# Kernel optimization log

Measured on AMD Instinct MI355X. Metric: run time of the kernel, lower is better.

Reference implementation:

```python
"""Hybrid parallel-head-group backbone for a flow-matching generator over latent tokens.

Inputs:
  x     (BATCH, SEQ, D_MODEL)      noisy latent tokens on a flattened GRID_W-wide grid
  c     (BATCH, D_MODEL)           per-sample conditioning vector (timestep + pooled condition)
  ctx   (BATCH, CTX_LEN, D_MODEL)  context token sequence (un-noised prefix, no grid, no position)
  c_ctx (D_MODEL,)                 learned constant conditioning vector for context tokens
  per-layer weights stacked on a leading DEPTH axis.
Output:
  latent stream (BATCH, SEQ, D_MODEL) after DEPTH layers.

Each layer: adaLN-modulated input -> ONE combined input projection whose columns are
partitioned among three head groups (differential attention | short gated conv | 2-D Fourier)
-> concatenation -> ONE output projection -> gated DeepNorm post-LN residual; then a
squared-ReLU MLP with the same gated DeepNorm post-LN residual. Context tokens run through
the same weights (modulated by c_ctx) and read only context; latent tokens attend to all
context keys plus all latent keys in one softmax.
"""
import math
import jax, jax.numpy as jnp
from jax import lax

D_MODEL = 1024
BATCH = 2
SEQ = 16384
DEPTH = 4

GRID_W = 64
CTX_LEN = 256

N_ATT_HEADS = 4
ATT_HEAD_DIM = 64
ATT_V_DIM = 2 * ATT_HEAD_DIM
QK_WIDTH = N_ATT_HEADS * 2 * ATT_HEAD_DIM
ATT_WIDTH = N_ATT_HEADS * ATT_V_DIM
CONV_WIDTH = D_MODEL // 4
CONV_WIDTH_K = 3
FOURIER_WIDTH = D_MODEL // 4
FOURIER_GROUPS = 4
FOURIER_GROUP_DIM = FOURIER_WIDTH // FOURIER_GROUPS

MIX_WIDTH = ATT_WIDTH + CONV_WIDTH + FOURIER_WIDTH
IN_WIDTH = 2 * QK_WIDTH + ATT_WIDTH + 3 * CONV_WIDTH + FOURIER_WIDTH
SPLITS = (QK_WIDTH, 2 * QK_WIDTH, 2 * QK_WIDTH + ATT_WIDTH,
          2 * QK_WIDTH + ATT_WIDTH + CONV_WIDTH,
          2 * QK_WIDTH + ATT_WIDTH + 2 * CONV_WIDTH,
          2 * QK_WIDTH + ATT_WIDTH + 3 * CONV_WIDTH)

D_FF = 4 * D_MODEL
Q_BLOCK = 128
ROPE_BASE = 10000.0
LN_EPS = 1e-5
RMS_EPS = 1e-5
DEEPNORM_ALPHA = (2 * DEPTH) ** 0.25
DEEPNORM_BETA = (8 * DEPTH) ** -0.25


def layer_norm(x, g, b):
    xf = x.astype(jnp.float32)
    mu = jnp.mean(xf, axis=-1, keepdims=True)
    var = jnp.mean(jnp.square(xf - mu), axis=-1, keepdims=True)
    y = (xf - mu) * lax.rsqrt(var + LN_EPS)
    return (y * g.astype(jnp.float32) + b.astype(jnp.float32)).astype(x.dtype)


def rms_norm(x, w):
    xf = x.astype(jnp.float32)
    y = xf * lax.rsqrt(jnp.mean(jnp.square(xf), axis=-1, keepdims=True) + RMS_EPS)
    return (y * w.astype(jnp.float32)).astype(x.dtype)


def modulate(x, shift, scale):
    return x * (1.0 + scale) + shift


def axial_rope(x, rows, cols):
    half = ATT_HEAD_DIM // 2
    quarter = half // 2
    inv_freq = 1.0 / (ROPE_BASE ** (jnp.arange(0, half, 2, dtype=jnp.float32) / half))

    def rot(xa, pos):
        ang = pos.astype(jnp.float32)[:, None] * inv_freq[None, :]
        cos = jnp.cos(ang)[None, :, None, None, :].astype(xa.dtype)
        sin = jnp.sin(ang)[None, :, None, None, :].astype(xa.dtype)
        x1, x2 = xa[..., :quarter], xa[..., quarter:]
        return jnp.concatenate([x1 * cos - x2 * sin, x2 * cos + x1 * sin], axis=-1)

    return jnp.concatenate([rot(x[..., :half], rows), rot(x[..., half:], cols)], axis=-1)


def split_proj(p):
    B, L, _ = p.shape
    q, k, v, u, gb, gc, f = jnp.split(p, SPLITS, axis=-1)
    q = q.reshape(B, L, N_ATT_HEADS, 2, ATT_HEAD_DIM)
    k = k.reshape(B, L, N_ATT_HEADS, 2, ATT_HEAD_DIM)
    v = v.reshape(B, L, N_ATT_HEADS, ATT_V_DIM)
    return q, k, v, u, gb, gc, f


def diff_attention(q, k, v, lam):
    s = jnp.einsum('bqhpd,bkhpd->bhpqk', q, k).astype(jnp.float32) * (ATT_HEAD_DIM ** -0.5)
    p = jax.nn.softmax(s, axis=-1)
    a = p[:, :, 0] - lam * p[:, :, 1]
    return jnp.einsum('bhqk,bkhe->bqhe', a.astype(v.dtype), v)


def diff_attention_blocked(q, k, v, lam):
    B, L = q.shape[0], q.shape[1]
    nb = L // Q_BLOCK
    qb = q.reshape(B, nb, Q_BLOCK, N_ATT_HEADS, 2, ATT_HEAD_DIM).transpose(1, 0, 2, 3, 4, 5)
    out = lax.map(lambda qi: diff_attention(qi, k, v, lam), qb)
    return out.transpose(1, 0, 2, 3, 4).reshape(B, L, N_ATT_HEADS, ATT_V_DIM)


def diff_head_out(o, subln_w, lam_init):
    B, L = o.shape[0], o.shape[1]
    return (rms_norm(o, subln_w) * (1.0 - lam_init)).reshape(B, L, ATT_WIDTH)


def short_conv(u, gb, gc, w, b):
    z = gc * u
    y = lax.conv_general_dilated(z, w[:, None, :].astype(z.dtype), window_strides=(1,),
                                 padding=((1, 1),), dimension_numbers=('NWC', 'WIO', 'NWC'),
                                 feature_group_count=CONV_WIDTH)
    return gb * (y + b)


def fourier_mix(f):
    B, L, _ = f.shape
    fg = f.reshape(B, L, FOURIER_GROUPS, FOURIER_GROUP_DIM).astype(jnp.float32)
    F = jnp.fft.fftn(fg, axes=(1, 3), norm='ortho')
    return jnp.real(F).reshape(B, L, FOURIER_WIDTH).astype(f.dtype)


def squared_relu_mlp(h, w_up, w_down):
    return jnp.square(jax.nn.relu(h @ w_up)) @ w_down


def setup_inputs(seed: int = 0) -> dict:
    key = jax.random.key(seed)
    ks = jax.random.split(key, 20)
    f32 = jnp.float32
    D = D_MODEL
    x = jax.random.normal(ks[0], (BATCH, SEQ, D), f32)
    c = jax.random.normal(ks[1], (BATCH, D), f32)
    ctx = jax.random.normal(ks[2], (BATCH, CTX_LEN, D), f32)
    c_ctx = jax.random.normal(ks[3], (D,), f32)
    w_mod = jax.random.normal(ks[4], (DEPTH, D, 6 * D), f32) * D ** -0.5
    b_mod = jax.random.normal(ks[5], (DEPTH, 6 * D), f32) * 0.02
    col_scale = jnp.ones((IN_WIDTH,), f32).at[2 * QK_WIDTH:2 * QK_WIDTH + ATT_WIDTH].set(DEEPNORM_BETA)
    w_in = jax.random.normal(ks[6], (DEPTH, D, IN_WIDTH), f32) * D ** -0.5 * col_scale
    diff_lambda = jax.random.normal(ks[7], (DEPTH, 4, ATT_HEAD_DIM), f32) * 0.1
    subln_w = 1.0 + 0.02 * jax.random.normal(ks[8], (DEPTH, ATT_V_DIM), f32)
    conv_w = jax.random.normal(ks[9], (DEPTH, CONV_WIDTH_K, CONV_WIDTH), f32) * CONV_WIDTH_K ** -0.5
    conv_b = jax.random.normal(ks[10], (DEPTH, CONV_WIDTH), f32) * 0.02
    w_out = jax.random.normal(ks[11], (DEPTH, MIX_WIDTH, D), f32) * MIX_WIDTH ** -0.5 * DEEPNORM_BETA
    ln1_g = 1.0 + 0.02 * jax.random.normal(ks[12], (DEPTH, D), f32)
    ln1_b = 0.02 * jax.random.normal(ks[13], (DEPTH, D), f32)
    w_up = jax.random.normal(ks[14], (DEPTH, D, D_FF), f32) * D ** -0.5 * DEEPNORM_BETA
    w_down = jax.random.normal(ks[15], (DEPTH, D_FF, D), f32) * D_FF ** -0.5 * DEEPNORM_BETA
    ln2_g = 1.0 + 0.02 * jax.random.normal(ks[16], (DEPTH, D), f32)
    ln2_b = 0.02 * jax.random.normal(ks[17], (DEPTH, D), f32)
    return {"x": x, "c": c, "ctx": ctx, "c_ctx": c_ctx, "w_mod": w_mod, "b_mod": b_mod,
            "w_in": w_in, "diff_lambda": diff_lambda, "subln_w": subln_w, "conv_w": conv_w,
            "conv_b": conv_b, "w_out": w_out, "ln1_g": ln1_g, "ln1_b": ln1_b, "w_up": w_up,
            "w_down": w_down, "ln2_g": ln2_g, "ln2_b": ln2_b}


def reference(x, c, ctx, c_ctx, w_mod, b_mod, w_in, diff_lambda, subln_w, conv_w, conv_b,
              w_out, ln1_g, ln1_b, w_up, w_down, ln2_g, ln2_b):
    B, S, D = x.shape
    ROWS = S // GRID_W
    rows = jnp.repeat(jnp.arange(ROWS), GRID_W)
    cols = jnp.tile(jnp.arange(GRID_W), ROWS)
    silu_c = jax.nn.silu(c)
    silu_cc = jax.nn.silu(c_ctx)

    for l in range(DEPTH):
        last = l == DEPTH - 1
        mod_x = (silu_c @ w_mod[l] + b_mod[l])[:, None, :]
        mod_c = (silu_cc @ w_mod[l] + b_mod[l])[None, None, :]
        sh1, sc1, g1, sh2, sc2, g2 = jnp.split(mod_x, 6, axis=-1)
        csh1, csc1, cg1, csh2, csc2, cg2 = jnp.split(mod_c, 6, axis=-1)

        lam_init = 0.8 - 0.6 * math.exp(-0.3 * l)
        lam_p = diff_lambda[l].astype(jnp.float32)
        lam = (jnp.exp(jnp.sum(lam_p[0] * lam_p[1])) - jnp.exp(jnp.sum(lam_p[2] * lam_p[3]))
               + lam_init)

        px = modulate(x, sh1, sc1) @ w_in[l]
        pc = modulate(ctx, csh1, csc1) @ w_in[l]
        qx, kx, vx, ux, gbx, gcx, fx = split_proj(px)
        qc, kc, vc, uc, gbc, gcc, fc = split_proj(pc)
        qx = axial_rope(qx, rows, cols)
        kx = axial_rope(kx, rows, cols)
        k_all = jnp.concatenate([kc, kx], axis=1)
        v_all = jnp.concatenate([vc, vx], axis=1)

        ox = diff_attention_blocked(qx, k_all, v_all, lam)
        mix_x = jnp.concatenate([
            diff_head_out(ox, subln_w[l], lam_init),
            short_conv(ux, gbx, gcx, conv_w[l], conv_b[l]),
            fourier_mix(fx)], axis=-1) @ w_out[l]
        x = layer_norm(DEEPNORM_ALPHA * x + g1 * mix_x, ln1_g[l], ln1_b[l])

        x = layer_norm(DEEPNORM_ALPHA * x + g2 * squared_relu_mlp(modulate(x, sh2, sc2), w_up[l], w_down[l]),
                       ln2_g[l], ln2_b[l])

        if not last:
            oc = diff_attention(qc, kc, vc, lam)
            mix_c = jnp.concatenate([
                diff_head_out(oc, subln_w[l], lam_init),
                short_conv(uc, gbc, gcc, conv_w[l], conv_b[l]),
                fourier_mix(fc)], axis=-1) @ w_out[l]
            ctx = layer_norm(DEEPNORM_ALPHA * ctx + cg1 * mix_c, ln1_g[l], ln1_b[l])
            ctx = layer_norm(DEEPNORM_ALPHA * ctx + cg2 * squared_relu_mlp(modulate(ctx, csh2, csc2), w_up[l], w_down[l]),
                             ln2_g[l], ln2_b[l])
    return x
```

## Files before the change

### kernel.hip

```cpp
#include <hip/hip_runtime.h>
#include <hip/hip_cooperative_groups.h>
#include <cstdio>
#include <cstdint>
namespace cg = cooperative_groups;

constexpr int DM = 1024, NBATCH = 2, SEQ = 16384, DEPTH = 4, CTXL = 256;
constexpr int RPB = CTXL + SEQ;
constexpr int MROWS = NBATCH * RPB;
constexpr int NIN = 2560, DFF = 4096;
constexpr int C_Q = 0, C_K = 512, C_V = 1024, C_U = 1536, C_GB = 1792, C_GC = 2048, C_F = 2304;
constexpr float LN_EPS = 1e-5f, RMS_EPS = 1e-5f;
constexpr float DN_ALPHA = 1.681792830507429f;

constexpr size_t WS_WIN = 0;
constexpr size_t WS_WOUT = WS_WIN + (size_t)DEPTH * NIN * DM * 2;
constexpr size_t WS_WUP = WS_WOUT + (size_t)DEPTH * DM * DM * 2;
constexpr size_t WS_WDN = WS_WUP + (size_t)DEPTH * DFF * DM * 2;
constexpr size_t WS_SMALL = WS_WDN + (size_t)DEPTH * DM * DFF * 2;
constexpr size_t SM_MOD = 0;
constexpr size_t SM_ROPEC = SM_MOD + (size_t)DEPTH * 3 * 6144 * 4;
constexpr size_t SM_ROPES = SM_ROPEC + 256 * 16 * 4;
constexpr size_t SM_W0T = SM_ROPES + 256 * 16 * 4;
constexpr size_t SM_W1 = SM_W0T + 128 * 64 * 2;
constexpr size_t SM_W2 = SM_W1 + 256 * 256 * 2;
constexpr size_t SM_WC = SM_W2 + 128 * 256 * 2;
constexpr size_t SM_TW = SM_WC + 256 * 512 * 2;
constexpr size_t SM_END = SM_TW + 128 * 128 * 8;
static_assert(SM_END <= (2u << 20), "small region");
constexpr size_t WS_XC = WS_SMALL + (2u << 20);
constexpr size_t WS_H = WS_XC + (size_t)NBATCH * CTXL * DM * 4;
constexpr size_t WS_MIX = WS_H + (size_t)MROWS * DM * 2;
constexpr size_t WS_R = WS_MIX + (size_t)MROWS * DM * 2;
constexpr size_t R_P = 0, R_OATT = (size_t)MROWS * NIN * 2, R_ZR = R_OATT + (size_t)MROWS * DM * 2, R_ZI = R_ZR + (size_t)MROWS * 256 * 2;
static_assert(R_ZI + (size_t)MROWS * 256 * 2 <= (size_t)MROWS * DFF * 2, "overlay");
constexpr size_t WS_END = WS_R + (size_t)MROWS * DFF * 2;
static_assert(WS_END <= 536870912ull, "workspace");
constexpr size_t YP_PLANE = (size_t)NBATCH * 128 * 128 * 256 * 2;
static_assert(2 * YP_PLANE <= (size_t)MROWS * DM * 2, "Y' planes inside H");

struct Params {
    const float *x, *c, *ctx, *c_ctx, *w_mod, *b_mod, *w_in, *diff_lambda, *subln_w, *conv_w, *conv_b, *w_out, *ln1_g, *ln1_b, *w_up, *w_down, *ln2_g, *ln2_b;
    float* out; unsigned char* ws;
};

namespace pg8 {
#define PG8_LAS __attribute__((address_space(3)))
typedef unsigned short bf16_t;
typedef short bf16x8 __attribute__((ext_vector_type(8)));
typedef float f32x4 __attribute__((ext_vector_type(4)));
typedef unsigned u32x4 __attribute__((ext_vector_type(4)));
constexpr int BM = 256, BK = 64, HALF = 128, HTB = HALF * BK * 2  , STAGE_BYTES = 8 * HTB, NXCD = 8, WGM = 8;

__host__ __device__ __forceinline__ int lds_byte(int r, int c) { const int st = (r >> 4) * 2 + (c >> 5), rr = r & 15, cc = c & 31, ob = rr * 64 + cc * 2; return st * 1024 + (ob ^ (((ob >> 9) & 1) << 5)); }
__host__ __device__ __forceinline__ void stage_rc(int b, int& R, int& C) { const int st = b / 1024, sb = b % 1024, swz = sb ^ (((sb >> 9) & 1) << 5); R = (st >> 1) * 16 + swz / 64; C = (st & 1) * 32 + (swz % 64) / 2; }
__host__ __device__ __forceinline__ int perm32(int rho) { const int n = rho >> 4, i = rho & 15; return 8 * (i >> 2) + 4 * n + (i & 3); }

struct Unit { int pm, pn; };
struct Gemm { const bf16_t* A; const bf16_t* Bt; int M, N, K; };
// ... 2 lines not shown
    int nM, nN, nwg, G, c;
    __host__ __device__ void init(int M, int N, int G_, int c_) { nM = M / BM; nN = N / BM; nwg = nM * nN; G = G_; c = c_; }
    __host__ __device__ bool next(int i, Unit& u) const {
        const long L = (long)i * G + c; if (L >= nwg) return false;
        int wgid = (int)L; { const int q = nwg / NXCD, r = nwg % NXCD, xcd = wgid % NXCD, off = wgid / NXCD; wgid = (xcd < r ? xcd * (q + 1) : r * (q + 1) + (xcd - r) * q) + off; }
        const int nig = WGM * nN, gid = wgid / nig, fm = gid * WGM, gsz = (nM - fm) < WGM ? (nM - fm) : WGM;
        u.pm = fm + ((wgid % nig) % gsz); u.pn = (wgid % nig) / gsz; return true;
    }
    __device__ __forceinline__ void a_ready(const Unit&) const {}
    __device__ __forceinline__ void done(const Unit&) const {}
};

__device__ __forceinline__ unsigned cvt_pk_bf16(float lo, float hi) { unsigned r; asm volatile("v_cvt_pk_bf16_f32 %0, %1, %2" : "=v"(r) : "v"(lo), "v"(hi)); return r; }
typedef float f32x2 __attribute__((ext_vector_type(2)));
template <class Epi, class Sched, bool ALIGN_EPI = false, bool SP2 = false>
__device__ __forceinline__ void gemm_phase(PG8_LAS unsigned char* lds, const Gemm g, const Sched& S, const Epi& E) {
    int tid_ = threadIdx.x; asm volatile("" : "+v"(tid_));
    const int tid = tid_, wid = __builtin_amdgcn_readfirstlane(tid >> 6), lane = tid & 63, wr = wid >> 2, wc = wid & 3, fr = lane & 15, fq = lane >> 4;
    const int K = g.K, nt = K / BK;
    unsigned voffA[2], voffB[2];
#pragma unroll
    for (int i = 0; i < 2; ++i) { int R, C; stage_rc(tid * 16 + i * 8192, R, C); const int Rb = Epi::PERM ? ((R & ~31) + perm32(R & 31)) : R;
        voffA[i] = (unsigned)(R * K + C) * 2u; voffB[i] = (unsigned)(Rb * K + C) * 2u; }
    const size_t kstep = (size_t)(BK * 2);
    const size_t hstep = (size_t)HALF * K * 2;
    const size_t tstep = 2 * hstep;
    const unsigned ldsw = (unsigned)wid * 1024u;
    const int aoff = lds_byte(wr * 64 + fr, fq * 8), boff = lds_byte(wc * 32 + fr, fq * 8);
#define PG8_SA(b, h) (((b) * 2 + (h)) * HTB)
#define PG8_SB(b, h) ((4 + (b) * 2 + (h)) * HTB)
#define PG8_STAGE(bufoff, gbase, voff) do { _Pragma("unroll") for (int _i = 0; _i < 2; ++_i) \
        __builtin_amdgcn_global_load_lds((const unsigned*)((const char*)(gbase) + (voff)[_i]), (PG8_LAS unsigned*)(lds + (bufoff) + ldsw + _i * 8192), 16, 0, 0); } while (0)
// ... 101 lines not shown
}

typedef unsigned short bf16_t;
typedef short bf16x8 __attribute__((ext_vector_type(8)));
typedef short s16x4 __attribute__((ext_vector_type(4)));
typedef float f32x4 __attribute__((ext_vector_type(4)));
typedef float f32x2 __attribute__((ext_vector_type(2)));
typedef float f32x16 __attribute__((ext_vector_type(16)));
typedef unsigned u32x4 __attribute__((ext_vector_type(4)));
typedef unsigned u32x2 __attribute__((ext_vector_type(2)));
using pg8::cvt_pk_bf16;
__device__ __forceinline__ bf16_t f2bf(float f) { return (bf16_t)(cvt_pk_bf16(f, f) & 0xffffu); }
__device__ __forceinline__ float bf2f(unsigned v) { return __uint_as_float(v << 16); }
__device__ __forceinline__ float bflo(unsigned w) { return __uint_as_float(w << 16); }
__device__ __forceinline__ float bfhi(unsigned w) { return __uint_as_float(w & 0xffff0000u); }
__device__ __forceinline__ float wave_sum(float v) {
#pragma unroll
    for (int o = 1; o < 64; o <<= 1) v += __shfl_xor(v, o);
    return v;
}
__device__ __forceinline__ int crow(int r, int hi) { return (r & 3) + 8 * (r >> 2) + 4 * hi; }
__device__ __forceinline__ float* xrow2(float* out, unsigned char* ws, int m) {
    const int b = m / RPB, j = m - b * RPB;
    return j < CTXL ? (float*)(ws + WS_XC) + (size_t)(b * CTXL + j) * DM : out + ((size_t)b * SEQ + (j - CTXL)) * DM;
}
__device__ __forceinline__ const float* modvec2(const unsigned char* ws, int l, int m) {
    const int b = m / RPB, j = m - b * RPB; const int s = j < CTXL ? 2 : b;
    return (const float*)(ws + WS_SMALL + SM_MOD) + (size_t)(l * 3 + s) * 6144;
}
#define xrow(p, m) xrow2((p).out, (p).ws, (m))
#define modvec(p, l, m) modvec2((p).ws, (l), (m))

constexpr float QSCALE = 0.125f * 1.4426950408889634f;
// ... 63 lines not shown
                    for (int n = 0; n < 2; ++n) { f32x4 v = acc[ai][bj][m][n];
                        v[0] = fmaxf(v[0], 0.f); v[1] = fmaxf(v[1], 0.f); v[2] = fmaxf(v[2], 0.f); v[3] = fmaxf(v[3], 0.f); v = v * v;
                        u32x2 w; w.x = cvt_pk_bf16(v[0], v[1]); w.y = cvt_pk_bf16(v[2], v[3]); *(u32x2*)(rowp + bj * 128 + n * 16) = w; }
            }
    }
};

struct XOrder {
    pg8::StaticOrder S;
    __device__ __forceinline__ void init(int N, int G, int c) { S.init(NBATCH * SEQ, N, G, c); }
    __device__ __forceinline__ bool next(int i, pg8::Unit& u) const { if (!S.next(i, u)) return false; u.pm += 1 + (u.pm >= 64 ? 1 : 0); return true; }
    __device__ __forceinline__ void a_ready(const pg8::Unit&) const {}
    __device__ __forceinline__ void done(const pg8::Unit&) const {}
};
template <class F>
__device__ __forceinline__ void ctx_gemm(const bf16_t* A, int lda, const bf16_t* Bt, int K, int nct, unsigned char* lds, const F& epi) {
    int tid_ = threadIdx.x; asm volatile("" : "+v"(tid_));
    const int lane = tid_ & 63, wid = __builtin_amdgcn_readfirstlane(tid_ >> 6), r = lane & 31, h = lane >> 5, kq = wid & 3, tp = wid >> 2;
    float* red = (float*)lds;
    const int ntile = 16 * nct, Kq = K >> 2;
    for (int t = blockIdx.x; 2 * t < ntile; t += gridDim.x) {
        const int T = 2 * t + tp, rt = T & 15, ct = T >> 4;
        const int row0 = (rt >> 3) * RPB + (rt & 7) * 32;
        const bf16_t* ap = A + (size_t)(row0 + r) * lda + kq * Kq + 8 * h;
        const bf16_t* bp = Bt + (size_t)(32 * ct + r) * K + kq * Kq + 8 * h;
        f32x16 acc = {};
#pragma unroll 8
        for (int k = 0; k < Kq; k += 16) { const bf16x8 a = *(const bf16x8*)(ap + k), b = *(const bf16x8*)(bp + k); acc = __builtin_amdgcn_mfma_f32_32x32x16_bf16(a, b, acc, 0, 0, 0); }
        if (kq != 0) {
#pragma unroll
            for (int reg = 0; reg < 16; ++reg) red[((tp * 4 + kq) * 16 + reg) * 64 + lane] = acc[reg];
        }
// ... 83 lines not shown
}
template <int D0> __device__ __forceinline__ void pv_one(f32x16& od, int vb, bf16x8 pa0, bf16x8 pa1, bf16x8 pa2, bf16x8 pa3) {
  const s16x4 l0 = tr_read<v_rd_off(D0, 0, 0)>(vb), h0 = tr_read<v_rd_off(D0, 0, 1)>(vb), l1 = tr_read<v_rd_off(D0, 1, 0)>(vb), h1 = tr_read<v_rd_off(D0, 1, 1)>(vb);
  const s16x4 l2 = tr_read<v_rd_off(D0, 2, 0)>(vb), h2 = tr_read<v_rd_off(D0, 2, 1)>(vb), l3 = tr_read<v_rd_off(D0, 3, 0)>(vb), h3 = tr_read<v_rd_off(D0, 3, 1)>(vb);
  asm volatile("s_waitcnt lgkmcnt(0)" ::: "memory"); SBAR();
#define PK(L, H) (bf16x8){L[0], L[1], L[2], L[3], H[0], H[1], H[2], H[3]}
  od = __builtin_amdgcn_mfma_f32_32x32x16_bf16(pa0, PK(l0, h0), od, 0, 0, 0);
  od = __builtin_amdgcn_mfma_f32_32x32x16_bf16(pa1, PK(l1, h1), od, 0, 0, 0);
  od = __builtin_amdgcn_mfma_f32_32x32x16_bf16(pa2, PK(l2, h2), od, 0, 0, 0);
  od = __builtin_amdgcn_mfma_f32_32x32x16_bf16(pa3, PK(l3, h3), od, 0, 0, 0);
#undef PK
}
__device__ __forceinline__ void pv_d0(f32x16* o, int vb, bf16x8 pa0, bf16x8 pa1, bf16x8 pa2, bf16x8 pa3) {
  pv_one<0>(o[0], vb, pa0, pa1, pa2, pa3); pv_one<1>(o[1], vb, pa0, pa1, pa2, pa3); pv_one<2>(o[2], vb, pa0, pa1, pa2, pa3); pv_one<3>(o[3], vb, pa0, pa1, pa2, pa3);
}
__device__ __forceinline__ void attn_unit(const bf16_t* Qb, const bf16_t* Kh, const bf16_t* Vh, bf16_t* Ob, int seq, char* lds) {
  int tid_ = threadIdx.x; asm volatile("" : "+v"(tid_));
  const int tid = tid_, wid = tid >> 6, lane = tid & 63, r32 = lane & 31, hi = lane >> 5;
  char* V_lds = lds; char* K_lds = lds + 2 * SHM_V;
  float* ws = (float*)(lds + 2 * SHM_V + 2 * SHM_K) + wid * 64; float* li_l = ws; float* al_l = ws + 32;
  float m_reg = 0.f, l_reg = 0; f32x16 o[4] = {}; bf16x8 qr[4]; f32x16 negm = f32x16{}; asm volatile("" : "+v"(negm));
  const bf16_t* Qw = Qb + (long)(wid * QBLK + r32) * LDQ + hi * 8;
#pragma unroll
  for (int d0 = 0; d0 < 4; ++d0) qr[d0] = *reinterpret_cast<const bf16x8*>(Qw + d0 * 16);
  const int sr = tid >> 4, sc = (tid & 15) * 8, vst0 = v_st(sr, sc), vst1 = v_st(32 + sr, sc);
  const int kr = tid >> 3, kc = (tid & 7) * 8, kst = KSWZ(kr, kc * 2);
  const int vb0 = (int)(uintptr_t)V_lds + v_rd_base(lane);
  struct { bf16x8 vs0, vs1, ks0; } sr_[2];
#define SLOAD(i, k0) do { sr_[i].vs0 = *reinterpret_cast<const bf16x8*>(&Vh[(long)((k0) + sr) * LDK + sc]); sr_[i].vs1 = *reinterpret_cast<const bf16x8*>(&Vh[(long)((k0) + 32 + sr) * LDK + sc]); \
    sr_[i].ks0 = *reinterpret_cast<const bf16x8*>(&Kh[(long)((k0) + kr) * LDK + kc]); } while (0)
#define SWRITE(b, i) do { *(bf16x8*)(V_lds + (b) * SHM_V + vst0) = sr_[i].vs0; *(bf16x8*)(V_lds + (b) * SHM_V + vst1) = sr_[i].vs1; \
    *(bf16x8*)(K_lds + (b) * SHM_K + kst) = sr_[i].ks0; } while (0)
// ... 102 lines not shown
        for (int kk = 0; kk < 256; kk += 16) { const bf16x8 bf = ldB_strided(Zp + (size_t)(kk + 8 * h) * 256, 256);
#pragma unroll
            for (int mt = 0; mt < 8; ++mt) { const bf16x8 a = *(const bf16x8*)(WC + (32 * mt + r) * 512 + part * 256 + kk + 8 * h); acc[mt] = MFMA32(a, bf, acc[mt]); } } }
#pragma unroll
    for (int mt = 0; mt < 8; ++mt)
#pragma unroll
        for (int reg = 0; reg < 16; ++reg) { const int k = 32 * mt + crow(reg, h);
            MIX[(size_t)(b * RPB + k) * DM + 768 + 32 * cb + r] = f2bf(acc[mt][reg]); }
}

__device__ __forceinline__ void ln_mod_row(float* xr, const float* g, const float* bta, const float* sh, const float* sc, bf16_t* hrow, int lane, bool do_ln) {
    f32x4 v[4]; float s = 0.f;
#pragma unroll
    for (int j = 0; j < 4; ++j) { v[j] = *((const f32x4*)xr + lane + 64 * j); s += (v[j][0] + v[j][1]) + (v[j][2] + v[j][3]); }
    if (do_ln) {
        const float mean = wave_sum(s) * (1.f / DM); float s2 = 0.f;
#pragma unroll
        for (int j = 0; j < 4; ++j) { v[j] = v[j] - mean; s2 += (v[j][0] * v[j][0] + v[j][1] * v[j][1]) + (v[j][2] * v[j][2] + v[j][3] * v[j][3]); }
        const float rstd = 1.f / sqrtf(wave_sum(s2) * (1.f / DM) + LN_EPS);
#pragma unroll
        for (int j = 0; j < 4; ++j) { const f32x4 gg = *((const f32x4*)g + lane + 64 * j), bb = *((const f32x4*)bta + lane + 64 * j); v[j] = v[j] * rstd * gg + bb; }
    }
#pragma unroll
    for (int j = 0; j < 4; ++j) *((f32x4*)xr + lane + 64 * j) = v[j];
    if (sh) {
#pragma unroll
        for (int j = 0; j < 4; ++j) { const f32x4 a = *((const f32x4*)sh + lane + 64 * j), c = *((const f32x4*)sc + lane + 64 * j); const f32x4 y = v[j] * (c + 1.0f) + a;
            u32x2 w; w.x = cvt_pk_bf16(y[0], y[1]); w.y = cvt_pk_bf16(y[2], y[3]); *((u32x2*)hrow + lane + 64 * j) = w; }
    }
}
__device__ __forceinline__ void conv_row(const bf16_t* P, const float* cw, const float* cbias, bf16_t* MIX, int m, int lane) {
    const int j = m % RPB; const bool hp = !(j == 0 || j == CTXL), hn = !(j == CTXL - 1 || j == RPB - 1);
    const bf16_t* pr = P + (size_t)m * NIN + 4 * lane;
    const u32x2 u1 = *(const u32x2*)(pr + C_U), c1 = *(const u32x2*)(pr + C_GC), gb = *(const u32x2*)(pr + C_GB);
// ... 7 lines not shown
    const f32x4 gbf = (f32x4){bflo(gb.x), bfhi(gb.x), bflo(gb.y), bfhi(gb.y)};
    const f32x4 y = gbf * (w0 * z0 + w1 * z1 + w2 * z2 + bb);
    u32x2 w; w.x = cvt_pk_bf16(y[0], y[1]); w.y = cvt_pk_bf16(y[2], y[3]);
    *(u32x2*)(MIX + (size_t)m * DM + 512 + 4 * lane) = w;
}
__device__ __forceinline__ void combine_row(const bf16_t* OATT, const float* subw, float lam, float one_m_li, bf16_t* MIX, int m, int lane) {
    const int h = lane >> 4, li = lane & 15;
    const bf16_t* op = OATT + (size_t)m * DM + h * 256 + 8 * li;
    const u32x4 a = *(const u32x4*)op, b = *(const u32x4*)(op + 128);
    float o[8];
    o[0] = bflo(a.x) - lam * bflo(b.x); o[1] = bfhi(a.x) - lam * bfhi(b.x); o[2] = bflo(a.y) - lam * bflo(b.y); o[3] = bfhi(a.y) - lam * bfhi(b.y);
    o[4] = bflo(a.z) - lam * bflo(b.z); o[5] = bfhi(a.z) - lam * bfhi(b.z); o[6] = bflo(a.w) - lam * bflo(b.w); o[7] = bfhi(a.w) - lam * bfhi(b.w);
    float ss = 0.f;
#pragma unroll
    for (int i = 0; i < 8; ++i) ss += o[i] * o[i];
    ss += __shfl_xor(ss, 1); ss += __shfl_xor(ss, 2); ss += __shfl_xor(ss, 4); ss += __shfl_xor(ss, 8);
    const float rs = (1.f / sqrtf(ss * (1.f / 128.f) + RMS_EPS)) * one_m_li;
    const f32x4 w0 = *(const f32x4*)(subw + 8 * li), w1 = *(const f32x4*)(subw + 8 * li + 4);
    u32x4 w; w.x = cvt_pk_bf16(o[0] * rs * w0[0], o[1] * rs * w0[1]); w.y = cvt_pk_bf16(o[2] * rs * w0[2], o[3] * rs * w0[3]);
    w.z = cvt_pk_bf16(o[4] * rs * w1[0], o[5] * rs * w1[1]); w.w = cvt_pk_bf16(o[6] * rs * w1[2], o[7] * rs * w1[3]);
    *(u32x4*)(MIX + (size_t)m * DM + h * 128 + 8 * li) = w;
}

__device__ __forceinline__ void transpose_item(const float* W, int K, int N, bf16_t* WT, float* scr, int item, int lane) {
    const int nblk = N / 32, kb = item / nblk, nb = item % nblk, k0 = 64 * kb, n0 = 32 * nb;
#pragma unroll 8
    for (int i = 0; i < 32; ++i) { const int kk = 2 * i + (lane >> 5); scr[kk * 33 + (lane & 31)] = W[(size_t)(k0 + kk) * N + n0 + (lane & 31)]; }
    asm volatile("s_waitcnt lgkmcnt(0)" ::: "memory");
    const int c = lane & 7;
#pragma unroll
    for (int j = 0; j < 4; ++j) { const int n = (lane >> 3) + 8 * j; const float* s = scr + (8 * c) * 33 + n;
        u32x4 o; o.x = cvt_pk_bf16(s[0 * 33], s[1 * 33]); o.y = cvt_pk_bf16(s[2 * 33], s[3 * 33]); o.z = cvt_pk_bf16(s[4 * 33], s[5 * 33]); o.w = cvt_pk_bf16(s[6 * 33], s[7 * 33]);
        *(u32x4*)(WT + (size_t)(n0 + n) * K + k0 + 8 * c) = o; }
    asm volatile("s_waitcnt lgkmcnt(0)" ::: "memory");
}
__device__ __forceinline__ float siluf(float x) { return x / (1.f + expf(-x)); }

constexpr int LDS_BYTES = 131072 + 1024;
constexpr int REP_ATT = 1, REP_MIXB = 1, REP_CD = 1;
__global__ void __launch_bounds__(512, 2) mega_fwd(Params p) {
    extern __shared__ __attribute__((aligned(16))) unsigned char lds[];
    cg::grid_group grid = cg::this_grid();
    const int tid = threadIdx.x, lane = tid & 63, wid = __builtin_amdgcn_readfirstlane(tid >> 6);
    const int G = gridDim.x, gw = blockIdx.x * 8 + wid, NGW = G * 8;
    unsigned char* ws = p.ws;
    bf16_t* Wt_in = (bf16_t*)(ws + WS_WIN); bf16_t* Wt_out = (bf16_t*)(ws + WS_WOUT); bf16_t* Wt_up = (bf16_t*)(ws + WS_WUP); bf16_t* Wt_dn = (bf16_t*)(ws + WS_WDN);
    float* modv = (float*)(ws + WS_SMALL + SM_MOD); float* ropec = (float*)(ws + WS_SMALL + SM_ROPEC); float* ropes = (float*)(ws + WS_SMALL + SM_ROPES);
    bf16_t* W0T = (bf16_t*)(ws + WS_SMALL + SM_W0T); bf16_t* W1 = (bf16_t*)(ws + WS_SMALL + SM_W1); bf16_t* W2 = (bf16_t*)(ws + WS_SMALL + SM_W2); bf16_t* WC = (bf16_t*)(ws + WS_SMALL + SM_WC);
    f32x2* tw = (f32x2*)(ws + WS_SMALL + SM_TW);
    bf16_t* H = (bf16_t*)(ws + WS_H); bf16_t* MIX = (bf16_t*)(ws + WS_MIX);
    bf16_t* Pb = (bf16_t*)(ws + WS_R + R_P); bf16_t* OATT = (bf16_t*)(ws + WS_R + R_OATT); bf16_t* Zr = (bf16_t*)(ws + WS_R + R_ZR); bf16_t* Zi = (bf16_t*)(ws + WS_R + R_ZI);
    bf16_t* HID = (bf16_t*)(ws + WS_R);
    bf16_t* Ypr = (bf16_t*)(ws + WS_H); bf16_t* Ypi = (bf16_t*)(ws + WS_H + YP_PLANE);
    __attribute__((address_space(3))) unsigned char* lds3 = (__attribute__((address_space(3))) unsigned char*)lds;

    {
        float* scr = (float*)(lds + wid * 16384);
        constexpr int I_IN = (DM / 64) * (NIN / 32), I_OUT = (DM / 64) * (DM / 32), I_UP = (DM / 64) * (DFF / 32), I_DN = (DFF / 64) * (DM / 32), I_L = I_IN + I_OUT + I_UP + I_DN;
        for (int it = gw; it < DEPTH * I_L; it += NGW) {
            const int l = it / I_L; int r = it - l * I_L;
            if (r < I_IN) { transpose_item(p.w_in + (size_t)l * DM * NIN, DM, NIN, Wt_in + (size_t)l * NIN * DM, scr, r, lane); continue; } r -= I_IN;
            if (r < I_OUT) { transpose_item(p.w_out + (size_t)l * DM * DM, DM, DM, Wt_out + (size_t)l * DM * DM, scr, r, lane); continue; } r -= I_OUT;
            if (r < I_UP) { transpose_item(p.w_up + (size_t)l * DM * DFF, DM, DFF, Wt_up + (size_t)l * DFF * DM, scr, r, lane); continue; } r -= I_UP;
            transpose_item(p.w_down + (size_t)l * DFF * DM, DFF, DM, Wt_dn + (size_t)l * DM * DFF, scr, r, lane);
        }
        __syncthreads();
        float* sv = (float*)lds; float* red = (float*)(lds + 12288);
        for (int i = tid; i < 3 * DM; i += 512) { const int s = i >> 10, k = i & 1023; sv[i] = siluf(s < 2 ? p.c[s * DM + k] : p.c_ctx[k]); }
        __syncthreads();
        for (int task = blockIdx.x; task < DEPTH * 96; task += G) {
            const int l = task / 96, n = (task % 96) * 64 + lane;
// ... 26 lines not shown
            tw[i] = (f32x2){__builtin_amdgcn_cosf(fr), __builtin_amdgcn_sinf(fr)}; }
    }
    grid.sync();
    for (int m = gw; m < MROWS; m += NGW) {
        const int b = m / RPB, j = m - b * RPB;
        const float* src = j < CTXL ? p.ctx + (size_t)(b * CTXL + j) * DM : p.x + ((size_t)b * SEQ + (j - CTXL)) * DM;
        float* xr = xrow(p, m); const float* mv = modvec(p, 0, m);
        f32x4 v[4];
#pragma unroll
        for (int q = 0; q < 4; ++q) v[q] = *((const f32x4*)src + lane + 64 * q);
#pragma unroll
        for (int q = 0; q < 4; ++q) { *((f32x4*)xr + lane + 64 * q) = v[q];
            const f32x4 a = *((const f32x4*)mv + lane + 64 * q), c = *((const f32x4*)(mv + DM) + lane + 64 * q); const f32x4 y = v[q] * (c + 1.0f) + a;
            u32x2 w; w.x = cvt_pk_bf16(y[0], y[1]); w.y = cvt_pk_bf16(y[2], y[3]); *((u32x2*)(H + (size_t)m * DM) + lane + 64 * q) = w; }
    }
    grid.sync();

#define PHASE_IDS() int tid_ = threadIdx.x; asm volatile("" : "+v"(tid_)); const int lane = tid_ & 63, wid = __builtin_amdgcn_readfirstlane(tid_ >> 6); const int gw = blockIdx.x * 8 + wid; (void)lane; (void)gw
#pragma nounroll
    for (int l = 0; l < DEPTH; ++l) {
        { pg8::Gemm g{H, Wt_in + (size_t)l * NIN * DM, MROWS, NIN, DM}; XOrder S; S.init(NIN, G, (int)blockIdx.x);
          EpiIn E{Pb, ropec, ropes};
          pg8::gemm_phase<EpiIn, XOrder, true, true>(lds3, g, S, E);
          ctx_gemm(H, DM, Wt_in + (size_t)l * NIN * DM, DM, NIN / 32, lds, CEpiIn{Pb}); }
        grid.sync();
        {
            PHASE_IDS();
            for (int rep = 0; rep < REP_ATT; ++rep)
            for (int uidx = blockIdx.x; uidx < 1024 + 16; uidx += G) {
                int b, h, pm_, qrow0, seq;
                if (uidx < 1024) { const int w = uidx & 255, i = uidx >> 8; const int xg = w & 7, li = w >> 3; b = xg >> 2; h = xg & 3; pm_ = i >> 1; const int qb = (i & 1) * 32 + li;
                    qrow0 = b * RPB + CTXL + qb * 256; seq = RPB; }
                else { const int c = uidx - 1024; b = c >> 3; h = (c >> 1) & 3; pm_ = c & 1; qrow0 = b * RPB; seq = CTXL; }
                const size_t krow0 = (size_t)b * RPB;
                att::attn_unit(Pb + (size_t)qrow0 * NIN + C_Q + h * 128 + pm_ * 64, Pb + krow0 * NIN + C_K + h * 128 + pm_ * 64, Pb + krow0 * NIN + C_V + h * 128,
                               OATT + (size_t)qrow0 * DM + h * 256 + pm_ * 128, seq, (char*)lds);
            }
            const float* cw = p.conv_w + (size_t)l * 3 * 256; const float* cbv = p.conv_b + (size_t)l * 256;
            for (int rep = 0; rep < REP_MIXB; ++rep) {
            for (int m = gw; m < MROWS; m += NGW) conv_row(Pb, cw, cbv, MIX, m, lane);
            for (int t = gw; t < (MROWS / 32) * 4; t += NGW) four_stage0(Pb, W0T, Zr, Zi, t >> 2, t & 3, lane); }
        }
        grid.sync();
        for (int rep = 0; rep < REP_CD; ++rep) {
        {
            PHASE_IDS();
            for (int t = gw; t < NBATCH * 1024; t += NGW) four_stage1(Zr, Zi, W1, tw, Ypr, Ypi, t >> 10, t & 1023, lane);
            for (int t = gw; t < NBATCH * 8; t += NGW) four_ctx(Zr, Zi, WC, MIX, t >> 3, t & 7, lane);
            const float* lp = p.diff_lambda + (size_t)l * 256;
            const float s1 = wave_sum(lp[lane] * lp[64 + lane]), s2 = wave_sum(lp[128 + lane] * lp[192 + lane]);
            const float lam_init = 0.8f - 0.6f * expf(-0.3f * (float)l);
            const float lam = expf(s1) - expf(s2) + lam_init;
            const float* subw = p.subln_w + (size_t)l * 128;
            for (int m = gw; m < MROWS; m += NGW) combine_row(OATT, subw, lam, 1.f - lam_init, MIX, m, lane);
        }
        grid.sync();
        { PHASE_IDS(); for (int t = gw; t < NBATCH * 128 * 8; t += NGW) four_stage2(Ypr, Ypi, W2, MIX, t >> 10, (t >> 3) & 127, t & 7, lane); }
        grid.sync();
        }
        { pg8::Gemm g{MIX, Wt_out + (size_t)l * DM * DM, MROWS, DM, DM}; XOrder S; S.init(DM, G, (int)blockIdx.x);
          EpiRes E{p.out, p.ws, l, 2048};
          pg8::gemm_phase<EpiRes, XOrder, true, true>(lds3, g, S, E);
          if (l + 1 < DEPTH) ctx_gemm(MIX, DM, Wt_out + (size_t)l * DM * DM, DM, DM / 32, lds, CEpiRes{p.out, p.ws, l, 2048}); }
        grid.sync();
        { PHASE_IDS(); for (int m = gw; m < MROWS; m += NGW) { const float* mv = modvec(p, l, m);
            ln_mod_row(xrow(p, m), p.ln1_g + (size_t)l * DM, p.ln1_b + (size_t)l * DM, mv + 3072, mv + 4096, H + (size_t)m * DM, lane, true); } }
        grid.sync();
        { pg8::Gemm g{H, Wt_up + (size_t)l * DFF * DM, MROWS, DFF, DM}; XOrder S; S.init(DFF, G, (int)blockIdx.x);
          EpiUp E{HID};
          pg8::gemm_phase<EpiUp, XOrder, true, true>(lds3, g, S, E);
          if (l + 1 < DEPTH) ctx_gemm(H, DM, Wt_up + (size_t)l * DFF * DM, DM, DFF / 32, lds, CEpiUp{HID}); }
        grid.sync();
        { pg8::Gemm g{HID, Wt_dn + (size_t)l * DM * DFF, MROWS, DM, DFF}; XOrder S; S.init(DM, G, (int)blockIdx.x);
          EpiRes E{p.out, p.ws, l, 5120};
          pg8::gemm_phase<EpiRes, XOrder, true, true>(lds3, g, S, E);
          if (l + 1 < DEPTH) ctx_gemm(HID, DFF, Wt_dn + (size_t)l * DM * DFF, DFF, DM / 32, lds, CEpiRes{p.out, p.ws, l, 5120}); }
        grid.sync();
        { PHASE_IDS(); for (int m = gw; m < MROWS; m += NGW) { const bool more = (l + 1 < DEPTH); const float* mv = modvec(p, more ? l + 1 : l, m);
            ln_mod_row(xrow(p, m), p.ln2_g + (size_t)l * DM, p.ln2_b + (size_t)l * DM, more ? mv : nullptr, mv + DM, H + (size_t)m * DM, lane, true); } }
        if (l + 1 < DEPTH) grid.sync();
    }
}

extern "C" void kernel_launch(void* const* d_in, const int* in_sizes, int n_in, void* d_out, int out_size, void* d_ws, size_t ws_size, hipStream_t stream) {
    static int grid = 0;
    if (grid == 0) {
        if (n_in != 18 || out_size != NBATCH * SEQ * DM || ws_size < WS_END) { fprintf(stderr, "kernel_launch: unexpected shapes (n_in %d out %d ws %zu)\n", n_in, out_size, ws_size); grid = -1; return; }
        int dev = 0, cus = 0, per_cu = 0;
        hipGetDevice(&dev); hipDeviceGetAttribute(&cus, hipDeviceAttributeMultiprocessorCount, dev);
        if (hipFuncSetAttribute((const void*)mega_fwd, hipFuncAttributeMaxDynamicSharedMemorySize, LDS_BYTES) != hipSuccess) { fprintf(stderr, "kernel_launch: hipFuncSetAttribute failed\n"); grid = -1; return; }
        hipOccupancyMaxActiveBlocksPerMultiprocessor(&per_cu, (const void*)mega_fwd, 512, LDS_BYTES);
        (void)hipGetLastError();
        if (per_cu < 1) per_cu = 1;
        grid = cus;
        if (grid <= 0) grid = 256;
    }
    if (grid < 0) return;
    Params p{};
    const float** f = (const float**)&p;
    for (int i = 0; i < 18; ++i) f[i] = (const float*)d_in[i];
    p.out = (float*)d_out; p.ws = (unsigned char*)d_ws;
    void* args[] = {&p};
    hipError_t e = hipLaunchCooperativeKernel((const void*)mega_fwd, dim3(grid), dim3(512), args, LDS_BYTES, stream);
    if (e != hipSuccess) fprintf(stderr, "cooperative launch failed: %s (grid %d)\n", hipGetErrorString(e), grid);
}
```

Measured before the change: 13.59 ms.

## Replace cooperative grid.sync with hierarchical per-XCD atomic barrier

Swaps every cooperative-groups grid.sync in the persistent megakernel for a custom two-level barrier. Blocks first count per XCD, then one leader per XCD arrives at a top-level counter, with agent-scope atomics, s_sleep spinning and a timeout escape. The control words live in a new workspace region that is zeroed with a memset before each launch. Thread ids are now rebuilt from wave id plus mbcnt, and shuffles go through ds_bpermute, which lowers register and VALU overhead. The risks are subtle memory-ordering bugs, the cost of the extra memset, and the timeout path silently breaking correctness.

```diff
diff --git a/kernel.hip b/kernel.hip
--- a/kernel.hip
+++ b/kernel.hip
@@ -34,7 +34,9 @@
 constexpr size_t R_P = 0, R_OATT = (size_t)MROWS * NIN * 2, R_ZR = R_OATT + (size_t)MROWS * DM * 2, R_ZI = R_ZR + (size_t)MROWS * 256 * 2;
 static_assert(R_ZI + (size_t)MROWS * 256 * 2 <= (size_t)MROWS * DFF * 2, "overlay");
 constexpr size_t WS_END = WS_R + (size_t)MROWS * DFF * 2;
-static_assert(WS_END <= 536870912ull, "workspace");
+constexpr size_t WS_CTL = WS_END;
+constexpr size_t CTL_BYTES = 65536;
+static_assert(WS_CTL + CTL_BYTES <= 536870912ull, "workspace");
 constexpr size_t YP_PLANE = (size_t)NBATCH * 128 * 128 * 256 * 2;
 static_assert(2 * YP_PLANE <= (size_t)MROWS * DM * 2, "Y' planes inside H");
 
@@ -42,6 +44,8 @@
     const float *x, *c, *ctx, *c_ctx, *w_mod, *b_mod, *w_in, *diff_lambda, *subln_w, *conv_w, *conv_b, *w_out, *ln1_g, *ln1_b, *w_up, *w_down, *ln2_g, *ln2_b;
     float* out; unsigned char* ws;
 };
+
+__device__ __forceinline__ int mk_tid(int wid_s) { int l; asm volatile("v_mbcnt_lo_u32_b32 %0, -1, 0\n\tv_mbcnt_hi_u32_b32 %0, -1, %0" : "=v"(l)); return wid_s * 64 + l; }
 
 namespace pg8 {
 #define PG8_LAS __attribute__((address_space(3)))
@@ -74,8 +78,8 @@
 __device__ __forceinline__ unsigned cvt_pk_bf16(float lo, float hi) { unsigned r; asm volatile("v_cvt_pk_bf16_f32 %0, %1, %2" : "=v"(r) : "v"(lo), "v"(hi)); return r; }
 typedef float f32x2 __attribute__((ext_vector_type(2)));
 template <class Epi, class Sched, bool ALIGN_EPI = false, bool SP2 = false>
-__device__ __forceinline__ void gemm_phase(PG8_LAS unsigned char* lds, const Gemm g, const Sched& S, const Epi& E) {
-    int tid_ = threadIdx.x; asm volatile("" : "+v"(tid_));
+__device__ __forceinline__ void gemm_phase(PG8_LAS unsigned char* lds, const Gemm g, const Sched& S, const Epi& E, const int wid_s) {
+    const int tid_ = mk_tid(wid_s);
     const int tid = tid_, wid = __builtin_amdgcn_readfirstlane(tid >> 6), lane = tid & 63, wr = wid >> 2, wc = wid & 3, fr = lane & 15, fq = lane >> 4;
     const int K = g.K, nt = K / BK;
     unsigned voffA[2], voffB[2];
@@ -207,9 +211,10 @@
 __device__ __forceinline__ float bf2f(unsigned v) { return __uint_as_float(v << 16); }
 __device__ __forceinline__ float bflo(unsigned w) { return __uint_as_float(w << 16); }
 __device__ __forceinline__ float bfhi(unsigned w) { return __uint_as_float(w & 0xffff0000u); }
-__device__ __forceinline__ float wave_sum(float v) {
-#pragma unroll
-    for (int o = 1; o < 64; o <<= 1) v += __shfl_xor(v, o);
+__device__ __forceinline__ float shfl_xor_l(float v, int o, int lane) { return __int_as_float(__builtin_amdgcn_ds_bpermute((lane ^ o) << 2, __float_as_int(v))); }
+__device__ __forceinline__ float wave_sum(float v, int lane) {
+#pragma unroll
+    for (int o = 1; o < 64; o <<= 1) v += shfl_xor_l(v, o, lane);
     return v;
 }
 __device__ __forceinline__ int crow(int r, int hi) { return (r & 3) + 8 * (r >> 2) + 4 * hi; }
@@ -303,8 +308,8 @@
     __device__ __forceinline__ void done(const pg8::Unit&) const {}
 };
 template <class F>
-__device__ __forceinline__ void ctx_gemm(const bf16_t* A, int lda, const bf16_t* Bt, int K, int nct, unsigned char* lds, const F& epi) {
-    int tid_ = threadIdx.x; asm volatile("" : "+v"(tid_));
+__device__ __forceinline__ void ctx_gemm(const bf16_t* A, int lda, const bf16_t* Bt, int K, int nct, unsigned char* lds, const F& epi, const int wid_s) {
+    const int tid_ = mk_tid(wid_s);
     const int lane = tid_ & 63, wid = __builtin_amdgcn_readfirstlane(tid_ >> 6), r = lane & 31, h = lane >> 5, kq = wid & 3, tp = wid >> 2;
     float* red = (float*)lds;
     const int ntile = 16 * nct, Kq = K >> 2;
@@ -418,8 +423,8 @@
 __device__ __forceinline__ void pv_d0(f32x16* o, int vb, bf16x8 pa0, bf16x8 pa1, bf16x8 pa2, bf16x8 pa3) {
   pv_one<0>(o[0], vb, pa0, pa1, pa2, pa3); pv_one<1>(o[1], vb, pa0, pa1, pa2, pa3); pv_one<2>(o[2], vb, pa0, pa1, pa2, pa3); pv_one<3>(o[3], vb, pa0, pa1, pa2, pa3);
 }
-__device__ __forceinline__ void attn_unit(const bf16_t* Qb, const bf16_t* Kh, const bf16_t* Vh, bf16_t* Ob, int seq, char* lds) {
-  int tid_ = threadIdx.x; asm volatile("" : "+v"(tid_));
+__device__ __forceinline__ void attn_unit(const bf16_t* Qb, const bf16_t* Kh, const bf16_t* Vh, bf16_t* Ob, int seq, char* lds, const int wid_s) {
+  const int tid_ = mk_tid(wid_s);
   const int tid = tid_, wid = tid >> 6, lane = tid & 63, r32 = lane & 31, hi = lane >> 5;
   char* V_lds = lds; char* K_lds = lds + 2 * SHM_V;
   float* ws = (float*)(lds + 2 * SHM_V + 2 * SHM_K) + wid * 64; float* li_l = ws; float* al_l = ws + 32;
@@ -552,10 +557,10 @@
 #pragma unroll
     for (int j = 0; j < 4; ++j) { v[j] = *((const f32x4*)xr + lane + 64 * j); s += (v[j][0] + v[j][1]) + (v[j][2] + v[j][3]); }
     if (do_ln) {
-        const float mean = wave_sum(s) * (1.f / DM); float s2 = 0.f;
+        const float mean = wave_sum(s, lane) * (1.f / DM); float s2 = 0.f;
 #pragma unroll
         for (int j = 0; j < 4; ++j) { v[j] = v[j] - mean; s2 += (v[j][0] * v[j][0] + v[j][1] * v[j][1]) + (v[j][2] * v[j][2] + v[j][3] * v[j][3]); }
-        const float rstd = 1.f / sqrtf(wave_sum(s2) * (1.f / DM) + LN_EPS);
+        const float rstd = 1.f / sqrtf(wave_sum(s2, lane) * (1.f / DM) + LN_EPS);
 #pragma unroll
         for (int j = 0; j < 4; ++j) { const f32x4 gg = *((const f32x4*)g + lane + 64 * j), bb = *((const f32x4*)bta + lane + 64 * j); v[j] = v[j] * rstd * gg + bb; }
     }
@@ -593,7 +598,7 @@
     float ss = 0.f;
 #pragma unroll
     for (int i = 0; i < 8; ++i) ss += o[i] * o[i];
-    ss += __shfl_xor(ss, 1); ss += __shfl_xor(ss, 2); ss += __shfl_xor(ss, 4); ss += __shfl_xor(ss, 8);
+    ss += shfl_xor_l(ss, 1, lane); ss += shfl_xor_l(ss, 2, lane); ss += shfl_xor_l(ss, 4, lane); ss += shfl_xor_l(ss, 8, lane);
     const float rs = (1.f / sqrtf(ss * (1.f / 128.f) + RMS_EPS)) * one_m_li;
     const f32x4 w0 = *(const f32x4*)(subw + 8 * li), w1 = *(const f32x4*)(subw + 8 * li + 4);
     u32x4 w; w.x = cvt_pk_bf16(o[0] * rs * w0[0], o[1] * rs * w0[1]); w.y = cvt_pk_bf16(o[2] * rs * w0[2], o[3] * rs * w0[3]);
@@ -615,8 +620,77 @@
 }
 __device__ __forceinline__ float siluf(float x) { return x / (1.f + expf(-x)); }
 
+#define LAS __attribute__((address_space(3)))
+#define XB_TMO      128
+#define XB_XCNT(j)  (256  + 64 * (j))
+#define XB_XSUB(j)  (1280 + 64 * (j))
+#define XB_XGEN(j)  (2304 + 64 * (j))
+#define XB_TOP      3328
+#define XB_TOPGEN   3392
+#define XCD_BAR_WORDS 3456
+#define XB_SPIN_CAP (1u << 23)
+
+__device__ __forceinline__ unsigned xb_ld(unsigned* p)              { return __hip_atomic_load(p, __ATOMIC_RELAXED, __HIP_MEMORY_SCOPE_AGENT); }
+__device__ __forceinline__ unsigned xb_add(unsigned* p, unsigned v) { return __hip_atomic_fetch_add(p, v, __ATOMIC_RELAXED, __HIP_MEMORY_SCOPE_AGENT); }
+__device__ __forceinline__ unsigned xb_xcc_id() { return (unsigned)__builtin_amdgcn_s_getreg((3 << 11) | 20) & 0xFu; }
+#define XB_SPIN(cond, bar) do { unsigned _sp = 0; while (cond) { __builtin_amdgcn_s_sleep(1); \
+    if ((++_sp & 255u) == 0u) { if (xb_ld(&(bar)[XB_TMO])) break; if (_sp > XB_SPIN_CAP) { atomicAdd(&(bar)[XB_TMO], 1u); break; } } } } while (0)
+
+struct XcdBarrier {
+    unsigned* bar; unsigned x;
+    volatile LAS unsigned* st;
+};
+
+__device__ __forceinline__ XcdBarrier xcd_barrier_post(unsigned* bar, volatile LAS unsigned* st) {
+    XcdBarrier b; b.bar = bar; b.x = xb_xcc_id(); b.st = st;
+    if (threadIdx.x == 0) (void)xb_add(&bar[XB_XCNT(b.x)], 1u);
+    return b;
+}
+__device__ __forceinline__ void xcd_barrier_complete(unsigned* bar, unsigned x, unsigned& nloc, unsigned& nx) {
+    const unsigned G = gridDim.x * gridDim.y * gridDim.z;
+    unsigned sum, cnt, mine, sp = 0u;
+    for (;;) {
+        sum = 0u; cnt = 0u; mine = 0u;
+#pragma unroll
+        for (unsigned j = 0; j < 16; ++j) { const unsigned c = xb_ld(&bar[XB_XCNT(j)]); sum += c; cnt += (c > 0u) ? 1u : 0u; mine = (j == x) ? c : mine; }
+        if (sum == G) break;
+        __builtin_amdgcn_s_sleep(1);
+        if ((++sp & 255u) == 0u) { if (xb_ld(&bar[XB_TMO])) break; if (sp > XB_SPIN_CAP) { atomicAdd(&bar[XB_TMO], 1u); break; } }
+    }
+    nloc = mine > 0u ? mine : 1u; nx = cnt > 0u ? cnt : 1u;
+}
+
+__device__ __forceinline__ void xcd_barrier(const XcdBarrier& b) {
+    asm volatile("s_waitcnt vmcnt(0)" ::: "memory");
+    __syncthreads();
+    if (threadIdx.x == 0) {
+        unsigned* bar = b.bar;
+        __builtin_amdgcn_s_waitcnt(0);
+        unsigned nloc = b.st[0], nx = b.st[1];
+        if (nloc == 0u) { xcd_barrier_complete(bar, b.x, nloc, nx); b.st[0] = nloc; b.st[1] = nx; }
+        const unsigned old = xb_add(&bar[XB_XSUB(b.x)], 1u);
+        const unsigned gen = old / nloc;
+        if (old + 1u == (gen + 1u) * nloc) {
+            __builtin_amdgcn_fence(__ATOMIC_RELEASE, "agent");
+            asm volatile("s_waitcnt vmcnt(0)" ::: "memory");
+            const unsigned og = xb_add(&bar[XB_TOP], 1u);
+            const unsigned tg = og / nx;
+            if (og + 1u == (tg + 1u) * nx) xb_add(&bar[XB_TOPGEN], 1u);
+            else XB_SPIN(xb_ld(&bar[XB_TOPGEN]) == tg, bar);
+            __builtin_amdgcn_fence(__ATOMIC_ACQUIRE, "agent");
+            xb_add(&bar[XB_XGEN(b.x)], 1u);
+            asm volatile("s_waitcnt vmcnt(0)" ::: "memory");
+        } else {
+            XB_SPIN(xb_ld(&bar[XB_XGEN(b.x)]) == gen, bar);
+            __builtin_amdgcn_fence(__ATOMIC_ACQUIRE, "agent");
+            asm volatile("s_waitcnt vmcnt(0)" ::: "memory");
+        }
+    }
+    __syncthreads();
+}
+
 constexpr int LDS_BYTES = 131072 + 1024;
-constexpr int REP_ATT = 1, REP_MIXB = 1, REP_CD = 1;
+constexpr int REP_ATT = 1, REP_MIXB = 1, REP_CD = 1, REP_GEMM = 1, REP_PRO = 1, EXTRA_SYNCS = 0;
 __global__ void __launch_bounds__(512, 2) mega_fwd(Params p) {
     extern __shared__ __attribute__((aligned(16))) unsigned char lds[];
     cg::grid_group grid = cg::this_grid();
@@ -632,8 +706,13 @@
     bf16_t* HID = (bf16_t*)(ws + WS_R);
     bf16_t* Ypr = (bf16_t*)(ws + WS_H); bf16_t* Ypi = (bf16_t*)(ws + WS_H + YP_PLANE);
     __attribute__((address_space(3))) unsigned char* lds3 = (__attribute__((address_space(3))) unsigned char*)lds;
-
-    {
+    volatile LAS unsigned* misc = (volatile LAS unsigned*)(lds3 + 131072);
+    if (tid < 4) misc[tid] = 0u;
+    __syncthreads();
+    (void)xcd_barrier_post((unsigned*)(ws + WS_CTL), misc);
+#define GSYNC() do { XcdBarrier b_; b_.bar = (unsigned*)(p.ws + WS_CTL); b_.x = xb_xcc_id(); b_.st = (volatile LAS unsigned*)((LAS unsigned char*)lds + 131072); xcd_barrier(b_); } while (0)
+
+    for (int rep = 0; rep < REP_PRO; ++rep) {
         float* scr = (float*)(lds + wid * 16384);
         constexpr int I_IN = (DM / 64) * (NIN / 32), I_OUT = (DM / 64) * (DM / 32), I_UP = (DM / 64) * (DFF / 32), I_DN = (DFF / 64) * (DM / 32), I_L = I_IN + I_OUT + I_UP + I_DN;
         for (int it = gw; it < DEPTH * I_L; it += NGW) {
@@ -690,18 +769,18 @@
             const f32x4 a = *((const f32x4*)mv + lane + 64 * q), c = *((const f32x4*)(mv + DM) + lane + 64 * q); const f32x4 y = v[q] * (c + 1.0f) + a;
             u32x2 w; w.x = cvt_pk_bf16(y[0], y[1]); w.y = cvt_pk_bf16(y[2], y[3]); *((u32x2*)(H + (size_t)m * DM) + lane + 64 * q) = w; }
     }
-    grid.sync();
-
-#define PHASE_IDS() int tid_ = threadIdx.x; asm volatile("" : "+v"(tid_)); const int lane = tid_ & 63, wid = __builtin_amdgcn_readfirstlane(tid_ >> 6); const int gw = blockIdx.x * 8 + wid; (void)lane; (void)gw
+    GSYNC();
+
+#define PHASE_IDS() const int tid_ = mk_tid(wid); const int lane = tid_ & 63; (void)lane
 #pragma nounroll
     for (int l = 0; l < DEPTH; ++l) {
+        for (int rep = 0; rep < REP_GEMM; ++rep)
         { pg8::Gemm g{H, Wt_in + (size_t)l * NIN * DM, MROWS, NIN, DM}; XOrder S; S.init(NIN, G, (int)blockIdx.x);
           EpiIn E{Pb, ropec, ropes};
-          pg8::gemm_phase<EpiIn, XOrder, true, true>(lds3, g, S, E);
-          ctx_gemm(H, DM, Wt_in + (size_t)l * NIN * DM, DM, NIN / 32, lds, CEpiIn{Pb}); }
-        grid.sync();
+          pg8::gemm_phase<EpiIn, XOrder, true, true>(lds3, g, S, E, wid);
+          ctx_gemm(H, DM, Wt_in + (size_t)l * NIN * DM, DM, NIN / 32, lds, CEpiIn{Pb}, wid); }
+        GSYNC();
         {
-            PHASE_IDS();
             for (int rep = 0; rep < REP_ATT; ++rep)
             for (int uidx = blockIdx.x; uidx < 1024 + 16; uidx += G) {
                 int b, h, pm_, qrow0, seq;
@@ -710,58 +789,61 @@
                 else { const int c = uidx - 1024; b = c >> 3; h = (c >> 1) & 3; pm_ = c & 1; qrow0 = b * RPB; seq = CTXL; }
                 const size_t krow0 = (size_t)b * RPB;
                 att::attn_unit(Pb + (size_t)qrow0 * NIN + C_Q + h * 128 + pm_ * 64, Pb + krow0 * NIN + C_K + h * 128 + pm_ * 64, Pb + krow0 * NIN + C_V + h * 128,
-                               OATT + (size_t)qrow0 * DM + h * 256 + pm_ * 128, seq, (char*)lds);
+                               OATT + (size_t)qrow0 * DM + h * 256 + pm_ * 128, seq, (char*)lds, wid);
             }
+            PHASE_IDS();
             const float* cw = p.conv_w + (size_t)l * 3 * 256; const float* cbv = p.conv_b + (size_t)l * 256;
             for (int rep = 0; rep < REP_MIXB; ++rep) {
             for (int m = gw; m < MROWS; m += NGW) conv_row(Pb, cw, cbv, MIX, m, lane);
             for (int t = gw; t < (MROWS / 32) * 4; t += NGW) four_stage0(Pb, W0T, Zr, Zi, t >> 2, t & 3, lane); }
         }
-        grid.sync();
+        GSYNC();
         for (int rep = 0; rep < REP_CD; ++rep) {
         {
             PHASE_IDS();
             for (int t = gw; t < NBATCH * 1024; t += NGW) four_stage1(Zr, Zi, W1, tw, Ypr, Ypi, t >> 10, t & 1023, lane);
             for (int t = gw; t < NBATCH * 8; t += NGW) four_ctx(Zr, Zi, WC, MIX, t >> 3, t & 7, lane);
             const float* lp = p.diff_lambda + (size_t)l * 256;
-            const float s1 = wave_sum(lp[lane] * lp[64 + lane]), s2 = wave_sum(lp[128 + lane] * lp[192 + lane]);
+            const float s1 = wave_sum(lp[lane] * lp[64 + lane], lane), s2 = wave_sum(lp[128 + lane] * lp[192 + lane], lane);
             const float lam_init = 0.8f - 0.6f * expf(-0.3f * (float)l);
             const float lam = expf(s1) - expf(s2) + lam_init;
             const float* subw = p.subln_w + (size_t)l * 128;
             for (int m = gw; m < MROWS; m += NGW) combine_row(OATT, subw, lam, 1.f - lam_init, MIX, m, lane);
         }
-        grid.sync();
+        GSYNC();
         { PHASE_IDS(); for (int t = gw; t < NBATCH * 128 * 8; t += NGW) four_stage2(Ypr, Ypi, W2, MIX, t >> 10, (t >> 3) & 127, t & 7, lane); }
-        grid.sync();
+        GSYNC();
         }
+        for (int rep = 0; rep < EXTRA_SYNCS; ++rep) GSYNC();
         { pg8::Gemm g{MIX, Wt_out + (size_t)l * DM * DM, MROWS, DM, DM}; XOrder S; S.init(DM, G, (int)blockIdx.x);
           EpiRes E{p.out, p.ws, l, 2048};
-          pg8::gemm_phase<EpiRes, XOrder, true, true>(lds3, g, S, E);
-          if (l + 1 < DEPTH) ctx_gemm(MIX, DM, Wt_out + (size_t)l * DM * DM, DM, DM / 32, lds, CEpiRes{p.out, p.ws, l, 2048}); }
-        grid.sync();
+          pg8::gemm_phase<EpiRes, XOrder, true, true>(lds3, g, S, E, wid);
+          if (l + 1 < DEPTH) ctx_gemm(MIX, DM, Wt_out + (size_t)l * DM * DM, DM, DM / 32, lds, CEpiRes{p.out, p.ws, l, 2048}, wid); }
+        GSYNC();
         { PHASE_IDS(); for (int m = gw; m < MROWS; m += NGW) { const float* mv = modvec(p, l, m);
             ln_mod_row(xrow(p, m), p.ln1_g + (size_t)l * DM, p.ln1_b + (size_t)l * DM, mv + 3072, mv + 4096, H + (size_t)m * DM, lane, true); } }
-        grid.sync();
+        GSYNC();
+        for (int rep = 0; rep < REP_GEMM; ++rep)
         { pg8::Gemm g{H, Wt_up + (size_t)l * DFF * DM, MROWS, DFF, DM}; XOrder S; S.init(DFF, G, (int)blockIdx.x);
           EpiUp E{HID};
-          pg8::gemm_phase<EpiUp, XOrder, true, true>(lds3, g, S, E);
-          if (l + 1 < DEPTH) ctx_gemm(H, DM, Wt_up + (size_t)l * DFF * DM, DM, DFF / 32, lds, CEpiUp{HID}); }
-        grid.sync();
+          pg8::gemm_phase<EpiUp, XOrder, true, true>(lds3, g, S, E, wid);
+          if (l + 1 < DEPTH) ctx_gemm(H, DM, Wt_up + (size_t)l * DFF * DM, DM, DFF / 32, lds, CEpiUp{HID}, wid); }
+        GSYNC();
         { pg8::Gemm g{HID, Wt_dn + (size_t)l * DM * DFF, MROWS, DM, DFF}; XOrder S; S.init(DM, G, (int)blockIdx.x);
           EpiRes E{p.out, p.ws, l, 5120};
-          pg8::gemm_phase<EpiRes, XOrder, true, true>(lds3, g, S, E);
-          if (l + 1 < DEPTH) ctx_gemm(HID, DFF, Wt_dn + (size_t)l * DM * DFF, DFF, DM / 32, lds, CEpiRes{p.out, p.ws, l, 5120}); }
-        grid.sync();
+          pg8::gemm_phase<EpiRes, XOrder, true, true>(lds3, g, S, E, wid);
+          if (l + 1 < DEPTH) ctx_gemm(HID, DFF, Wt_dn + (size_t)l * DM * DFF, DFF, DM / 32, lds, CEpiRes{p.out, p.ws, l, 5120}, wid); }
+        GSYNC();
         { PHASE_IDS(); for (int m = gw; m < MROWS; m += NGW) { const bool more = (l + 1 < DEPTH); const float* mv = modvec(p, more ? l + 1 : l, m);
             ln_mod_row(xrow(p, m), p.ln2_g + (size_t)l * DM, p.ln2_b + (size_t)l * DM, more ? mv : nullptr, mv + DM, H + (size_t)m * DM, lane, true); } }
-        if (l + 1 < DEPTH) grid.sync();
+        if (l + 1 < DEPTH) GSYNC();
     }
 }
 
 extern "C" void kernel_launch(void* const* d_in, const int* in_sizes, int n_in, void* d_out, int out_size, void* d_ws, size_t ws_size, hipStream_t stream) {
     static int grid = 0;
     if (grid == 0) {
-        if (n_in != 18 || out_size != NBATCH * SEQ * DM || ws_size < WS_END) { fprintf(stderr, "kernel_launch: unexpected shapes (n_in %d out %d ws %zu)\n", n_in, out_size, ws_size); grid = -1; return; }
+        if (n_in != 18 || out_size != NBATCH * SEQ * DM || ws_size < WS_CTL + CTL_BYTES) { fprintf(stderr, "kernel_launch: unexpected shapes (n_in %d out %d ws %zu)\n", n_in, out_size, ws_size); grid = -1; return; }
         int dev = 0, cus = 0, per_cu = 0;
         hipGetDevice(&dev); hipDeviceGetAttribute(&cus, hipDeviceAttributeMultiprocessorCount, dev);
         if (hipFuncSetAttribute((const void*)mega_fwd, hipFuncAttributeMaxDynamicSharedMemorySize, LDS_BYTES) != hipSuccess) { fprintf(stderr, "kernel_launch: hipFuncSetAttribute failed\n"); grid = -1; return; }
@@ -772,6 +854,7 @@
         if (grid <= 0) grid = 256;
     }
     if (grid < 0) return;
+    if (hipMemsetAsync((char*)d_ws + WS_CTL, 0, CTL_BYTES, stream) != hipSuccess) { fprintf(stderr, "kernel_launch: memset of the barrier words failed\n"); return; }
     Params p{};
     const float** f = (const float**)&p;
     for (int i = 0; i < 18; ++i) f[i] = (const float*)d_in[i];
```

Result: faster. 13.04 ms (-4.1%).
